# Performance work log

Hardware: AMD Instinct MI355X
Metric: run time of the kernel (lower is better)

## Reference

```python
import math
import jax, jax.numpy as jnp
from jax import lax

D_MODEL = 2048
BATCH = 4
SEQ = 4096
DEPTH = 2

GRID_W = 64
CTX_LEN = 256
ATTN_WIDTH = D_MODEL // 2
DA_HEAD_DIM = 128
DA_HEADS = ATTN_WIDTH // (2 * DA_HEAD_DIM)
SSM_WIDTH = D_MODEL // 4
SSM_GROUP = 16
SSM_GROUPS = SSM_WIDTH // SSM_GROUP
SSM_STATE = 64
FOURIER_WIDTH = D_MODEL - ATTN_WIDTH - SSM_WIDTH
FOURIER_HEADS = 4
FOURIER_GROUP = FOURIER_WIDTH // FOURIER_HEADS
MIX_WIDTH = ATTN_WIDTH + SSM_WIDTH + FOURIER_WIDTH
IN_WIDTH = 3 * ATTN_WIDTH + SSM_WIDTH + FOURIER_WIDTH
D_FF = -(-8 * D_MODEL // (3 * 256)) * 256
N_MOD = 6
Q_BLOCK = 128
ROPE_BASE = 10000.0
ROPE_PAIRS = DA_HEAD_DIM // 4
NORM_EPS = 1e-6
SUBLN_EPS = 1e-5
DT_MIN = 1e-3
DT_MAX = 1e-1
C_SCALE = 0.5


def rmsnorm(x, g, eps=NORM_EPS):
    xf = x.astype(jnp.float32)
    y = xf * lax.rsqrt(jnp.mean(xf * xf, axis=-1, keepdims=True) + eps)
    return (y * g.astype(jnp.float32)).astype(x.dtype)


def rope_tables(n_tokens):
    rows = n_tokens // GRID_W
    r = jnp.broadcast_to(jnp.arange(rows, dtype=jnp.float32)[:, None], (rows, GRID_W)).reshape(-1)
    col = jnp.broadcast_to(jnp.arange(GRID_W, dtype=jnp.float32)[None, :], (rows, GRID_W)).reshape(-1)
    inv = ROPE_BASE ** (-jnp.arange(ROPE_PAIRS, dtype=jnp.float32) / ROPE_PAIRS)
    ang = jnp.stack([r[:, None] * inv, col[:, None] * inv], axis=1)
    return jnp.cos(ang), jnp.sin(ang)


def apply_rope2d(x, cos, sin):
    b, t, h, m, d = x.shape
    xf = x.astype(jnp.float32).reshape(b, t, h, m, 2, 2, ROPE_PAIRS)
    x1, x2 = xf[..., 0, :], xf[..., 1, :]
    cs = cos[None, :, None, None]
    sn = sin[None, :, None, None]
    out = jnp.stack([x1 * cs - x2 * sn, x2 * cs + x1 * sn], axis=-2)
    return out.reshape(b, t, h, m, d).astype(x.dtype)


def diff_attend(q, k, v, lam):
    s = jnp.einsum('bqhcd,bkhcd->bhcqk', q, k).astype(jnp.float32) * (DA_HEAD_DIM ** -0.5)
    p = jax.nn.softmax(s, axis=-1)
    a = p[:, :, 0] - lam * p[:, :, 1]
    return jnp.einsum('bhqk,bkhe->bqhe', a.astype(v.dtype), v)


def diff_attention(q, k, v, qc, kc, vc, lam_q1, lam_k1, lam_q2, lam_k2, g_subln, lam_init, cos, sin, need_ctx):
    f32 = jnp.float32
    b, t = q.shape[:2]
    lam = (jnp.exp(jnp.sum(lam_q1.astype(f32) * lam_k1.astype(f32)))
           - jnp.exp(jnp.sum(lam_q2.astype(f32) * lam_k2.astype(f32))) + lam_init)
    q = apply_rope2d(q, cos, sin)
    k = apply_rope2d(k, cos, sin)
    k_all = jnp.concatenate([kc, k], axis=1)
    v_all = jnp.concatenate([vc, v], axis=1)
    nq = t // Q_BLOCK
    qb = q.reshape(b, nq, Q_BLOCK, DA_HEADS, 2, DA_HEAD_DIM).swapaxes(0, 1)
    o = lax.map(lambda blk: diff_attend(blk, k_all, v_all, lam), qb)
    o = o.swapaxes(0, 1).reshape(b, t, DA_HEADS, 2 * DA_HEAD_DIM)

    def finish(o_):
        return (rmsnorm(o_, g_subln, SUBLN_EPS) * (1.0 - lam_init)).reshape(o_.shape[0], o_.shape[1], ATTN_WIDTH)

    out = finish(o)
    out_c = finish(diff_attend(qc, kc, vc, lam)) if need_ctx else None
    return out, out_c


def _scan_combine(left, right):
    a1, b1 = left
    a2, b2 = right
    return a1 * a2, a2 * b1 + b2


def linear_recurrence(a_bar, bu, reverse):
    a_full = jnp.broadcast_to(a_bar, bu.shape)
    return lax.associative_scan(_scan_combine, (a_full, bu), reverse=reverse, axis=1)[1]


def s5_bidirectional(u, uc, a_re, a_im, log_dt, b_re, b_im, c_re, c_im, d_skip, w_glu, b_glu, need_ctx):
    f32 = jnp.float32
    bsz, t = u.shape[:2]
    ug = u.astype(f32).reshape(bsz, t, SSM_GROUPS, SSM_GROUP)
    ucg = uc.astype(f32).reshape(bsz, uc.shape[1], SSM_GROUPS, SSM_GROUP)
    dsk = d_skip.astype(f32).reshape(SSM_GROUPS, SSM_GROUP)
    y = dsk * ug
    yc = dsk * ucg if need_ctx else None
    u_cplx = ug.astype(jnp.complex64)
    uc_cplx = ucg.astype(jnp.complex64)
    for direction in range(2):
        rev = direction == 1
        lam_a = lax.complex(a_re[direction].astype(f32), a_im[direction].astype(f32))
        dt = jnp.exp(log_dt[direction].astype(f32))[:, None]
        a_bar = jnp.exp(lam_a * dt)
        b_bar = ((a_bar - 1.0) / lam_a)[:, :, None] * lax.complex(b_re[direction].astype(f32), b_im[direction].astype(f32))
        c_mat = lax.complex(c_re[direction].astype(f32), c_im[direction].astype(f32))
        h_ctx = linear_recurrence(a_bar, jnp.einsum('btgh,gph->btgp', uc_cplx, b_bar), rev)
        h0 = h_ctx[:, 0] if rev else h_ctx[:, -1]
        bu = jnp.einsum('btgh,gph->btgp', u_cplx, b_bar)
        edge = -1 if rev else 0
        bu = bu.at[:, edge].add(a_bar * h0)
        h = linear_recurrence(a_bar, bu, rev)
        y = y + jnp.real(jnp.einsum('btgp,ghp->btgh', h, c_mat))
        if need_ctx:
            yc = yc + jnp.real(jnp.einsum('btgp,ghp->btgh', h_ctx, c_mat))

    def glu(yy):
        g = jax.nn.gelu(yy.reshape(yy.shape[0], yy.shape[1], SSM_WIDTH))
        return g * jax.nn.sigmoid(g @ w_glu.astype(f32) + b_glu.astype(f32))

    out = glu(y).astype(u.dtype)
    out_c = glu(yc).astype(uc.dtype) if need_ctx else None
    return out, out_c


def fourier_mix(u, w_four, b_four):
    bsz, t = u.shape[:2]
    ug = u.astype(jnp.float32).reshape(bsz, t, FOURIER_HEADS, FOURIER_GROUP)
    mixed = jnp.real(jnp.fft.fft2(ug, axes=(1, 3), norm='ortho')).astype(u.dtype)
    out = jnp.einsum('btgc,gcd->btgd', mixed, w_four) + b_four
    return out.reshape(bsz, t, FOURIER_WIDTH)


def split_in(z):
    b, t = z.shape[:2]
    q = z[..., :ATTN_WIDTH].reshape(b, t, DA_HEADS, 2, DA_HEAD_DIM)
    k = z[..., ATTN_WIDTH:2 * ATTN_WIDTH].reshape(b, t, DA_HEADS, 2, DA_HEAD_DIM)
    v = z[..., 2 * ATTN_WIDTH:3 * ATTN_WIDTH].reshape(b, t, DA_HEADS, 2 * DA_HEAD_DIM)
    u_ssm = z[..., 3 * ATTN_WIDTH:3 * ATTN_WIDTH + SSM_WIDTH]
    u_four = z[..., 3 * ATTN_WIDTH + SSM_WIDTH:]
    return q, k, v, u_ssm, u_four


def swiglu(h, w_gate, w_up, w_down):
    return (jax.nn.silu(h @ w_gate) * (h @ w_up)) @ w_down


def setup_inputs(seed: int = 0) -> dict:
    key = jax.random.key(seed)
    ks = jax.random.split(key, 32)
    f32 = jnp.float32
    L, D, G, P, H = DEPTH, D_MODEL, SSM_GROUPS, SSM_STATE, SSM_GROUP

    def nrm(k, shape, scale):
        return jax.random.normal(k, shape, f32) * scale

    n_idx = jnp.arange(P, dtype=f32)
    return {
        'x': nrm(ks[0], (BATCH, SEQ, D), 1.0),
        'c': nrm(ks[1], (BATCH, D), 1.0),
        'ctx': nrm(ks[2], (BATCH, CTX_LEN, D), 1.0),
        'c_ctx': nrm(ks[3], (D,), 1.0),
        'w_mod': nrm(ks[4], (L, D, N_MOD * D), D ** -0.5),
        'b_mod': nrm(ks[5], (L, N_MOD * D), 0.01),
        'g_mix_pre': 1.0 + nrm(ks[6], (L, D), 0.02),
        'g_mix_post': 1.0 + nrm(ks[7], (L, D), 0.02),
        'g_ffn_pre': 1.0 + nrm(ks[8], (L, D), 0.02),
        'g_ffn_post': 1.0 + nrm(ks[9], (L, D), 0.02),
        'w_in': nrm(ks[10], (L, D, IN_WIDTH), D ** -0.5),
        'w_out': nrm(ks[11], (L, MIX_WIDTH, D), MIX_WIDTH ** -0.5),
        'lam_q1': nrm(ks[12], (L, DA_HEAD_DIM), 0.1),
        'lam_k1': nrm(ks[13], (L, DA_HEAD_DIM), 0.1),
        'lam_q2': nrm(ks[14], (L, DA_HEAD_DIM), 0.1),
        'lam_k2': nrm(ks[15], (L, DA_HEAD_DIM), 0.1),
        'g_subln': 1.0 + nrm(ks[16], (L, 2 * DA_HEAD_DIM), 0.02),
        'ssm_a_re': -0.5 + nrm(ks[17], (L, 2, G, P), 0.01),
        'ssm_a_im': math.pi * n_idx + nrm(ks[18], (L, 2, G, P), 0.01),
        'ssm_log_dt': jax.random.uniform(ks[19], (L, 2, G), f32, minval=math.log(DT_MIN), maxval=math.log(DT_MAX)),
        'ssm_b_re': nrm(ks[20], (L, 2, G, P, H), (2 * H) ** -0.5),
        'ssm_b_im': nrm(ks[21], (L, 2, G, P, H), (2 * H) ** -0.5),
        'ssm_c_re': nrm(ks[22], (L, 2, G, H, P), C_SCALE),
        'ssm_c_im': nrm(ks[23], (L, 2, G, H, P), C_SCALE),
        'ssm_d': nrm(ks[24], (L, SSM_WIDTH), 1.0),
        'w_glu': nrm(ks[25], (L, SSM_WIDTH, SSM_WIDTH), SSM_WIDTH ** -0.5),
        'b_glu': nrm(ks[26], (L, SSM_WIDTH), 0.01),
        'w_four': nrm(ks[27], (L, FOURIER_HEADS, FOURIER_GROUP, FOURIER_GROUP), FOURIER_GROUP ** -0.5),
        'b_four': nrm(ks[28], (L, FOURIER_HEADS, FOURIER_GROUP), 0.01),
        'w_gate': nrm(ks[29], (L, D, D_FF), D ** -0.5),
        'w_up': nrm(ks[30], (L, D, D_FF), D ** -0.5),
        'w_down': nrm(ks[31], (L, D_FF, D), D_FF ** -0.5),
    }


def reference(x, c, ctx, c_ctx, w_mod, b_mod, g_mix_pre, g_mix_post, g_ffn_pre, g_ffn_post, w_in, w_out,
              lam_q1, lam_k1, lam_q2, lam_k2, g_subln, ssm_a_re, ssm_a_im, ssm_log_dt, ssm_b_re, ssm_b_im,
              ssm_c_re, ssm_c_im, ssm_d, w_glu, b_glu, w_four, b_four, w_gate, w_up, w_down):
    n_tok = x.shape[1]
    cos, sin = rope_tables(n_tok)
    xl, xc = x, ctx
    for l in range(DEPTH):
        need_ctx = l < DEPTH - 1
        lam_init = 0.8 - 0.6 * math.exp(-0.3 * l)
        m = (jax.nn.silu(c) @ w_mod[l] + b_mod[l]).reshape(c.shape[0], 1, N_MOD, D_MODEL)
        mc = (jax.nn.silu(c_ctx) @ w_mod[l] + b_mod[l]).reshape(1, 1, N_MOD, D_MODEL)

        h = rmsnorm(xl, g_mix_pre[l]) * (1.0 + m[:, :, 1]) + m[:, :, 0]
        hc = rmsnorm(xc, g_mix_pre[l]) * (1.0 + mc[:, :, 1]) + mc[:, :, 0]
        q, k, v, u_ssm, u_four = split_in(h @ w_in[l])
        qc, kc, vc, uc_ssm, uc_four = split_in(hc @ w_in[l])
        att, att_c = diff_attention(q, k, v, qc, kc, vc, lam_q1[l], lam_k1[l], lam_q2[l], lam_k2[l],
                                    g_subln[l], lam_init, cos, sin, need_ctx)
        ssm, ssm_c = s5_bidirectional(u_ssm, uc_ssm, ssm_a_re[l], ssm_a_im[l], ssm_log_dt[l], ssm_b_re[l],
                                      ssm_b_im[l], ssm_c_re[l], ssm_c_im[l], ssm_d[l], w_glu[l], b_glu[l], need_ctx)
        four = fourier_mix(u_four, w_four[l], b_four[l])
        mix = jnp.concatenate([att, ssm, four], axis=-1) @ w_out[l]
        xl = xl + m[:, :, 2] * rmsnorm(mix, g_mix_post[l])

        f = swiglu(rmsnorm(xl, g_ffn_pre[l]) * (1.0 + m[:, :, 4]) + m[:, :, 3], w_gate[l], w_up[l], w_down[l])
        xl = xl + m[:, :, 5] * rmsnorm(f, g_ffn_post[l])

        if need_ctx:
            four_c = fourier_mix(uc_four, w_four[l], b_four[l])
            mix_c = jnp.concatenate([att_c, ssm_c, four_c], axis=-1) @ w_out[l]
            xc = xc + mc[:, :, 2] * rmsnorm(mix_c, g_mix_post[l])
            fc = swiglu(rmsnorm(xc, g_ffn_pre[l]) * (1.0 + mc[:, :, 4]) + mc[:, :, 3], w_gate[l], w_up[l], w_down[l])
            xc = xc + mc[:, :, 5] * rmsnorm(fc, g_ffn_post[l])
    return xl
```

## Files before the change

### kernel.hip

```cpp
#include <hip/hip_runtime.h>
#include <hip/hip_cooperative_groups.h>
#include <cstdio>
#include <cstdint>
namespace cg = cooperative_groups;

typedef unsigned short bf16_t;
using bf16x8 = __attribute__((ext_vector_type(8))) short;
using s16x4  = __attribute__((ext_vector_type(4))) short;
using f32x4  = __attribute__((ext_vector_type(4))) float;
using f32x16 = __attribute__((ext_vector_type(16))) float;
using u32x4  = __attribute__((ext_vector_type(4))) unsigned;
using u32x2  = __attribute__((ext_vector_type(2))) unsigned;
#define LAS __attribute__((address_space(3)))

constexpr int NB = 4, SEQ = 4096, CTXL = 256, TPB = SEQ + CTXL  , TT = NB * TPB  ;
constexpr int DM = 2048, NIN = 4608, DFF = 5632, NMODC = 6 * DM  ;
constexpr int NTHREADS = 512, SHM_BYTES = 131072;

constexpr size_t al256(size_t x) { return (x + 255) / 256 * 256; }
constexpr size_t OFF_X    = 0;
constexpr size_t OFF_WIN  = OFF_X + (size_t)TT * DM * 2;
constexpr size_t OFF_WOUT = OFF_WIN + (size_t)NIN * DM * 2;
constexpr size_t OFF_WGU  = OFF_WOUT + (size_t)DM * DM * 2;
constexpr size_t OFF_WD   = OFF_WGU + (size_t)2 * DFF * DM * 2;
// ... 380 lines not shown
#pragma unroll
    for (int k = 0; k < 4; ++k) { const float cr = p.ssm_c_re[ci + k], cim = p.ssm_c_im[ci + k]; const float2 w = pw[k]; v[2 * k] = cr * w.x - cim * w.y; v[2 * k + 1] = -(cr * w.y + cim * w.x); }
    u32x4 o = {cvtpk(v[0], v[1]), cvtpk(v[2], v[3]), cvtpk(v[4], v[5]), cvtpk(v[6], v[7])}; *(u32x4*)(TF + ((size_t)g * 512 + n) * 768 + 512 + d * 128 + pq * 8) = o; }
}
__device__ __forceinline__ void ssm_build_t(const Params& p, const Ctx& c, int l) {
  const float* MK = (const float*)(p.ws + OFF_MK) + (size_t)l * 32 * 2 * 32 * 256; bf16_t* TF = (bf16_t*)(p.ws + OFF_TF);
  for (long i = c.gtid; i < 32L * 512 * 32 * 2; i += c.nthr) { const int hh = (int)(i & 1), s = (int)((i >> 1) & 31), n = (int)((i >> 6) & 511), g = (int)(i >> 15), h = n & 15, t = n >> 4;
    const int lag = t - s; float v[8];
    if (lag != 0) { const float* m = MK + ((size_t)((g * 2 + (lag < 0 ? 1 : 0)) * 32 + (lag < 0 ? -lag : lag)) * 16 + h) * 16 + hh * 8;
#pragma unroll
      for (int k = 0; k < 8; ++k) v[k] = m[k]; }
    else { const float* m0 = MK + ((size_t)((g * 2) * 32) * 16 + h) * 16 + hh * 8; const float* m1 = MK + ((size_t)((g * 2 + 1) * 32) * 16 + h) * 16 + hh * 8; const float dsk = p.ssm_d[(size_t)l * 512 + g * 16 + h];
#pragma unroll
      for (int k = 0; k < 8; ++k) v[k] = m0[k] + m1[k] + ((hh * 8 + k) == h ? dsk : 0.f); }
    u32x4 o = {cvtpk(v[0], v[1]), cvtpk(v[2], v[3]), cvtpk(v[4], v[5]), cvtpk(v[6], v[7])}; *(u32x4*)(TF + ((size_t)g * 512 + n) * 768 + s * 16 + hh * 8) = o; }
}
__device__ __forceinline__ void ssm_carry(const Params& p, const Ctx& c, int l) {
  if (c.wid != 0) return;
  const float2* PW = (const float2*)(p.ws + OFF_PW) + (size_t)l * 32 * 2 * 33 * 64; const float* SB = (const float*)(p.ws + OFF_Z2 + Z2_SB); bf16_t* UG = (bf16_t*)(p.ws + OFF_Z2 + Z2_UG);
  for (int i = c.blk * 64 + c.lane; i < NB * 32 * 2 * 64; i += c.nblk * 64) { const int pp = i & 63, d = (i >> 6) & 1, g = (i >> 7) & 31, b = i >> 12;
    const float2 a32 = PW[((size_t)(g * 2 + d) * 33 + 32) * 64 + pp]; float hr = 0.f, hi = 0.f;
    const size_t rbase = (size_t)g * 768 + b * 136; const int col = (d * 64 + pp) * 2;
#pragma unroll 8
    for (int k = 0; k < 136; ++k) { const int ch = d == 0 ? k : (k < 8 ? 7 - k : 143 - k);
      const float2 s = *(const float2*)(SB + (rbase + ch) * 256 + col);
      *(unsigned*)(UG + (rbase + ch) * 768 + 512 + col) = cvtpk(hr, hi);
      const float nr = a32.x * hr - a32.y * hi + s.x, ni = a32.x * hi + a32.y * hr + s.y; hr = nr; hi = ni; } }
}

__device__ __forceinline__ void phase0a(const Params& p, const Ctx& c, float* lds) {
  for (int i = c.tid; i < 5 * DM; i += NTHREADS) { const float v = i < 4 * DM ? p.c[i] : p.c_ctx[i - 4 * DM]; lds[i] = v * sigmoidf_(v); }
  __syncthreads();
  {
    float* MP = (float*)(p.ws + OFF_MP);
    for (long it = c.gtid; it < 16 * 6144; it += c.nthr) {
      const int cq = (int)(it % 6144), ks = (int)(it / 6144); const int gc = cq * 4, l = gc / NMODC, col = gc % NMODC;
      const float* wp = p.w_mod + ((size_t)l * DM + (size_t)ks * 128) * NMODC + col;
      f32x4 a[5] = {};
#pragma unroll 8
      for (int k = 0; k < 128; ++k) { const f32x4 w = *(const f32x4*)(wp + (size_t)k * NMODC);
#pragma unroll
        for (int v = 0; v < 5; ++v) a[v] += w * lds[v * DM + ks * 128 + k]; }
#pragma unroll
      for (int v = 0; v < 5; ++v) *(f32x4*)(MP + ((size_t)ks * 5 + v) * 24576 + gc) = a[v];
    }
  }
  __syncthreads();
  {
    float* rc = (float*)(p.ws + OFF_ROPE); float* rs = rc + 64 * 32;
    for (long i = c.gtid; i < 64 * 32; i += c.nthr) { const int pos = (int)(i >> 5), pp = (int)(i & 31);
      const float inv = (float)exp2(-(double)pp / 32.0 * 13.287712379549449); float s, cc; my_sincos((float)pos * inv, s, cc); rc[i] = cc; rs[i] = s; }
  }
  {
    bf16_t* DL = (bf16_t*)(p.ws + OFF_DFTL);
    for (long i = c.gtid; i < 2L * 4096 * 512; i += c.nthr) { const int part = (int)(i >> 21), k = (int)((i >> 9) & 4095), t0 = (int)(i & 511) * 8; float v[8];
#pragma unroll
      for (int j = 0; j < 8; ++j) { const float ph = (float)((k * (t0 + j)) & 4095) * (1.f / 4096.f); v[j] = (part ? __builtin_amdgcn_sinf(ph) : __builtin_amdgcn_cosf(ph)) * (1.f / 64.f); }
      u32x4 w = {cvtpk(v[0], v[1]), cvtpk(v[2], v[3]), cvtpk(v[4], v[5]), cvtpk(v[6], v[7])}; *(u32x4*)(DL + i * 8) = w; }
    bf16_t* DC = (bf16_t*)(p.ws + OFF_DFTC);
    for (long i = c.gtid; i < 2L * 256 * 32; i += c.nthr) { const int part = (int)(i >> 13), k = (int)((i >> 5) & 255), t0 = (int)(i & 31) * 8; float v[8];
#pragma unroll
      for (int j = 0; j < 8; ++j) { const float ph = (float)((k * (t0 + j)) & 255) * (1.f / 256.f); v[j] = (part ? __builtin_amdgcn_sinf(ph) : __builtin_amdgcn_cosf(ph)) * (1.f / 16.f); }
      u32x4 w = {cvtpk(v[0], v[1]), cvtpk(v[2], v[3]), cvtpk(v[4], v[5]), cvtpk(v[6], v[7])}; *(u32x4*)(DC + i * 8) = w; }
  }
  {
    float* W = (float*)(p.ws + OFF_WCS);
    for (long i = c.gtid; i < 2L * 2 * 4 * 128 * 128; i += c.nthr) { const int d = (int)(i & 127), cc = (int)((i >> 7) & 127), g = (int)((i >> 14) & 3), cs = (int)((i >> 16) & 1), l = (int)(i >> 17);
      const float* wf = p.w_four + ((size_t)(l * 4 + g) * 128) * 128 + d; float a = 0.f;
      for (int j = 0; j < 128; ++j) { const float ph = (float)((j * cc) & 127) * (1.f / 128.f); a += (cs ? __builtin_amdgcn_sinf(ph) : __builtin_amdgcn_cosf(ph)) * wf[(size_t)j * 128]; }
      W[i] = a * 0.08838834764831845f; }
  }
}

__device__ __forceinline__ void reduce_mod(const Params& p, const Ctx& c) {
  const float* MP = (const float*)(p.ws + OFF_MP); float* MOD = (float*)(p.ws + OFF_MOD);
  for (long o = c.gtid; o < 5L * 24576; o += c.nthr) { const int v = (int)(o / 24576), gc = (int)(o % 24576), l = gc / NMODC, col = gc % NMODC;
    float a = p.b_mod[gc];
#pragma unroll
    for (int ks = 0; ks < 16; ++ks) a += MP[((size_t)ks * 5 + v) * 24576 + gc];
    MOD[(size_t)(l * 5 + v) * NMODC + col] = a; }
}

__device__ __forceinline__ void prenorm_row(const f32x4 (&x)[8], float rinv, const float* g, const float* sc, const float* sh, bf16_t* dst, int lane) {
#pragma unroll
  for (int i = 0; i < 8; ++i) { const int col = (lane + 64 * i) * 4; const f32x4 gg = *(const f32x4*)(g + col), s1 = *(const f32x4*)(sc + col), s0 = *(const f32x4*)(sh + col);
    const f32x4 y = (x[i] * rinv * gg) * (s1 + 1.f) + s0; u32x2 o = {cvtpk(y[0], y[1]), cvtpk(y[2], y[3])}; *(u32x2*)(dst + col) = o; }
}
__device__ __forceinline__ float sumsq8(const f32x4 (&x)[8]) { float s = 0.f;
#pragma unroll
  for (int i = 0; i < 8; ++i) s += x[i][0] * x[i][0] + x[i][1] * x[i][1] + x[i][2] * x[i][2] + x[i][3] * x[i][3];
  return wave_sum(s); }

typedef _Float16 h16x4 __attribute__((ext_vector_type(4)));
__device__ __forceinline__ f32x4 ldx(const _Float16* p) { const h16x4 h = *(const h16x4*)p; return __builtin_convertvector(h, f32x4); }
__device__ __forceinline__ void stx(_Float16* p, f32x4 v) { *(h16x4*)p = __builtin_convertvector(v, h16x4); }
__device__ __forceinline__ const float* xrow_src(const Params& p, int l, int b, int t, int row) {
  const float* base = t < CTXL ? p.ctx : p.x; const size_t off = t < CTXL ? ((size_t)b * CTXL + t) * DM : ((size_t)b * SEQ + (t - CTXL)) * DM; return base + off;
}
__device__ __forceinline__ void phase_prenorm(const Params& p, const Ctx& c, int l) {
  bf16_t* Hn = (bf16_t*)(p.ws + OFF_HN);
  for (int row = c.gwave; row < TT; row += c.nwave) { const int b = row / TPB, t = row % TPB, v = t < CTXL ? 4 : b;
    f32x4 x[8]; const f32x4* xr = (const f32x4*)xrow_src(p, l, b, t, row);
#pragma unroll
    for (int i = 0; i < 8; ++i) x[i] = xr[c.lane + 64 * i];
    const float rinv = rsqrtf(sumsq8(x) * (1.f / DM) + 1e-6f);
    prenorm_row(x, rinv, p.g_mix_pre + (size_t)l * DM, modp(p, l, v, 1), modp(p, l, v, 0), Hn + (size_t)row * DM, c.lane); }
}
__device__ __forceinline__ void phase_postmix(const Params& p, const Ctx& c, int l, bool last) {
  _Float16* X = (_Float16*)(p.ws + OFF_X); const bf16_t* MIX = (const bf16_t*)(p.ws + OFF_Z1); bf16_t* Hn = (bf16_t*)(p.ws + OFF_HN);
  for (int row = c.gwave; row < TT; row += c.nwave) { const int b = row / TPB, t = row % TPB, v = t < CTXL ? 4 : b; if (last && t < CTXL) continue;
    f32x4 m[8], x[8]; const u32x2* mr = (const u32x2*)(MIX + (size_t)row * DM); _Float16* xr = X + (size_t)row * DM; const f32x4* xs = (const f32x4*)xrow_src(p, 0, b, t, row);
    if (t < CTXL) { const u32x2* sl = (const u32x2*)(p.ws + OFF_Z2) + ((size_t)b * CTXL + t) * (DM / 4);
#pragma unroll
      for (int i = 0; i < 8; ++i) { m[i] = (f32x4){0.f, 0.f, 0.f, 0.f}; x[i] = xs[c.lane + 64 * i]; }
      for (int s = 0; s < 8; ++s) {
#pragma unroll
// ... 45 lines not shown
    if (it < nmain + nextra) { const int j = it - nmain; u.pm = (j / 10) * 17; u.pn = 4 + (j % 10); return true; }
    return false;
  }
  __device__ __forceinline__ const char* pA(const gm::Unit& u) const { return A + (size_t)u.pm * strA; }
  __device__ __forceinline__ const char* pB(const gm::Unit& u) const { return B + (size_t)u.pn * strB; }
};

struct EpiIn {
  bf16_t *Qb, *Kb, *Vb, *UG, *PT; const float *rc, *rs;
  __device__ __forceinline__ void operator()(const Acc& acc, const gm::Unit& u, int wr, int wc, int fr, int fq) const {
    const int pm = u.pm, pn = u.pn; const bool isctx = (pm % 17) == 0; const int brow = pm * 256;
#pragma unroll
    for (int ai = 0; ai < 2; ++ai)
#pragma unroll
      for (int m = 0; m < 4; ++m) { const int row = brow + ai * 128 + wr * 64 + m * 16 + fr;
        if (pn < 8) { bf16_t* dst = Qb + (size_t)(pn >> 2) * TT * 1024 + (size_t)row * 1024 + (pn & 3) * 256 + wc * 32 + fq * 4;
          f32x4 cs = {1.f, 1.f, 1.f, 1.f}, sn = {0.f, 0.f, 0.f, 0.f};
          if (!isctx) { const int tl = (row % TPB) - CTXL; const int pos = (wc >> 1) ? (tl & 63) : (tl >> 6); const int p0 = (wc & 1) * 16 + fq * 4;
            cs = *(const f32x4*)(rc + pos * 32 + p0); sn = *(const f32x4*)(rs + pos * 32 + p0); }
#pragma unroll
          for (int bj = 0; bj < 2; ++bj) { const f32x4 v1 = acc[ai][bj][m][0], v2 = acc[ai][bj][m][1]; const f32x4 o1 = v1 * cs - v2 * sn, o2 = v2 * cs + v1 * sn;
            u32x2 w1 = {cvtpk(o1[0], o1[1]), cvtpk(o1[2], o1[3])}, w2 = {cvtpk(o2[0], o2[1]), cvtpk(o2[2], o2[3])};
            *(u32x2*)(dst + bj * 128) = w1; *(u32x2*)(dst + bj * 128 + 16) = w2; } }
        else if (pn < 12) { bf16_t* dst = Vb + (size_t)row * 1024 + (pn - 8) * 256 + wc * 32 + fq * 4;
#pragma unroll
          for (int bj = 0; bj < 2; ++bj)
#pragma unroll
            for (int n = 0; n < 2; ++n) { const f32x4 v = acc[ai][bj][m][n]; u32x2 w = {cvtpk(v[0], v[1]), cvtpk(v[2], v[3])}; *(u32x2*)(dst + bj * 128 + n * 16) = w; } }
        else if (pn < 14) { const int b = row / TPB, t = row % TPB; bf16_t* dst = UG + ((size_t)(b * 136 + (t >> 5))) * 768 + (t & 31) * 16 + ((fq * 4) & 15);
#pragma unroll
          for (int bj = 0; bj < 2; ++bj)
#pragma unroll
            for (int n = 0; n < 2; ++n) { const int g = ((pn - 12) * 256 + bj * 128 + wc * 32 + n * 16 + fq * 4) >> 4; const f32x4 v = acc[ai][bj][m][n];
              u32x2 w = {cvtpk(v[0], v[1]), cvtpk(v[2], v[3])}; *(u32x2*)(dst + (size_t)g * 768 * 768) = w; } }
        else {
          const int b = pm / 17, tt = pm % 17, part = (pn - 14) >> 1; const size_t cb = (size_t)(part * NB + b) * 512 + (pn & 1) * 256; const size_t ld = tt == 0 ? 256 : 4096;
          bf16_t* dstm = PT + (tt == 0 ? (size_t)2 * NB * 512 * 4096 + cb * 256 : cb * 4096 + (size_t)(tt - 1) * 256) + ai * 128 + wr * 64 + m * 16 + fr;
#pragma unroll
          for (int bj = 0; bj < 2; ++bj)
#pragma unroll
            for (int n = 0; n < 2; ++n) { const f32x4 v = acc[ai][bj][m][n]; const unsigned w0 = cvtpk(v[0], v[1]), w1 = cvtpk(v[2], v[3]); bf16_t* d = dstm + (size_t)(bj * 128 + wc * 32 + n * 16 + fq * 4) * ld;
              d[0] = (bf16_t)(w0 & 0xffff); d[ld] = (bf16_t)(w0 >> 16); d[2 * ld] = (bf16_t)(w1 & 0xffff); d[3 * ld] = (bf16_t)(w1 >> 16); } } }
  }
};
__device__ __forceinline__ void phase_gemm_in(const Params& p, const Ctx& c, int l, LAS unsigned char* lds) {
  SchedMN S; S.A = p.ws + OFF_HN; S.B = p.ws + OFF_WIN; S.strA = (size_t)256 * DM * 2; S.strB = (size_t)256 * DM * 2; S.blk = c.blk; S.nblk = c.nblk;
  S.nM = l == 0 ? 68 : 64; S.latonly = l == 0 ? 0 : 1;
  { S.nN = 18; S.pn0 = 0; S.nextra = l == 0 ? 0 : 40;
    EpiIn E; E.PT = (bf16_t*)(p.ws + OFF_Z2 + Z2_CAT); E.Qb = (bf16_t*)(p.ws + OFF_Z1 + Z1_Q); E.Kb = (bf16_t*)(p.ws + OFF_Z1 + Z1_K); E.Vb = (bf16_t*)(p.ws + OFF_Z1 + Z1_V); E.UG = (bf16_t*)(p.ws + OFF_Z2 + Z2_UG);
    E.rc = (const float*)(p.ws + OFF_ROPE); E.rs = E.rc + 64 * 32;
    gm::gemm_phase<true>(lds, DM, DM, DM, S, E); }
}

template <int LAT> struct SchedFour {
  const bf16_t *DM_, *PT; int blk, nblk;
  __device__ __forceinline__ bool next(int i, gm::Unit& u) const { const int it = i * nblk + blk; if (it >= (LAT ? 256 : 16)) return false; u.pm = it; u.pn = 0; return true; }
  __device__ __forceinline__ const char* pA(const gm::Unit& u) const { const int it = u.pm;
    if (LAT) { const int kt = it & 15, part = (it >> 5) & 1; return (const char*)(DM_ + ((size_t)part * 4096 + kt * 256) * 4096); }
    const int part = (it >> 1) & 1; return (const char*)(DM_ + (size_t)part * 256 * 256); }
  __device__ __forceinline__ const char* pB(const gm::Unit& u) const { const int it = u.pm;
    if (LAT) { const int nt_ = (it >> 4) & 1, part = (it >> 5) & 1, b = it >> 6; return (const char*)(PT + ((size_t)(part * NB + b) * 512 + nt_ * 256) * 4096); }
    const int nt_ = it & 1, part = (it >> 1) & 1, b = it >> 2; return (const char*)(PT + (size_t)2 * NB * 512 * 4096 + ((size_t)(part * NB + b) * 512 + nt_ * 256) * 256); }
};
template <int LAT> struct EpiFour {
  float *FC, *FS;
  __device__ __forceinline__ void operator()(const Acc& acc, const gm::Unit& u, int wr, int wc, int fr, int fq) const { const int it = u.pm; int kt, nt_, part, b, toff;
    if (LAT) { kt = it & 15; nt_ = (it >> 4) & 1; part = (it >> 5) & 1; b = it >> 6; toff = CTXL; } else { kt = 0; nt_ = it & 1; part = (it >> 1) & 1; b = it >> 2; toff = 0; }
    float* dst = FC + (size_t)part * TT * 512 + ((size_t)b * TPB + toff + kt * 256) * 512 + nt_ * 256 + wc * 32 + fq * 4;
#pragma unroll
    for (int ai = 0; ai < 2; ++ai)
#pragma unroll
      for (int m = 0; m < 4; ++m) { float* dr = dst + (size_t)(ai * 128 + wr * 64 + m * 16 + fr) * 512;
#pragma unroll
        for (int bj = 0; bj < 2; ++bj)
#pragma unroll
          for (int n = 0; n < 2; ++n) *(f32x4*)(dr + bj * 128 + n * 16) = acc[ai][bj][m][n]; }
  }
};
__device__ __forceinline__ void phase_fourier(const Params& p, const Ctx& c, int l, LAS unsigned char* lds) {
  const bf16_t* PT = (const bf16_t*)(p.ws + OFF_Z2 + Z2_CAT);
  float* FC = (float*)(p.ws + OFF_Z2 + Z2_FC); float* FS = (float*)(p.ws + OFF_Z2 + Z2_FS);
  { const SchedFour<1> S{(const bf16_t*)(p.ws + OFF_DFTL), PT, c.blk, c.nblk}; const EpiFour<1> E{FC, FS}; gm::gemm_phase<true>(lds, 4096, 4096, 4096, S, E); }
  if (l == 0) { const SchedFour<0> S{(const bf16_t*)(p.ws + OFF_DFTC), PT, c.blk, c.nblk}; const EpiFour<0> E{FC, FS}; gm::gemm_phase<true>(lds, 256, 256, 256, S, E); }
}

struct SchedSsmS { const char *UG, *EM; int blk, nblk;
  __device__ __forceinline__ bool next(int i, gm::Unit& u) const { const int it = i * nblk + blk; if (it >= 96) return false; u.pm = it; u.pn = 0; return true; }
  __device__ __forceinline__ const char* pA(const gm::Unit& u) const { const int g = u.pm / 3, pm = u.pm % 3; return UG + ((size_t)g * 768 + pm * 256) * 768 * 2; }
  __device__ __forceinline__ const char* pB(const gm::Unit& u) const { const int g = u.pm / 3; return EM + (size_t)g * 256 * 512 * 2; } };
struct EpiSsmS { float* SB;
  __device__ __forceinline__ void operator()(const Acc& acc, const gm::Unit& u, int wr, int wc, int fr, int fq) const { const int g = u.pm / 3, pm = u.pm % 3;
#pragma unroll
    for (int ai = 0; ai < 2; ++ai)
#pragma unroll
      for (int m = 0; m < 4; ++m) { const int r = pm * 256 + ai * 128 + wr * 64 + m * 16 + fr; if (r >= 544) continue; float* dr = SB + ((size_t)g * 768 + r) * 256 + wc * 32 + fq * 4;
#pragma unroll
        for (int bj = 0; bj < 2; ++bj)
#pragma unroll
          for (int n = 0; n < 2; ++n) *(f32x4*)(dr + bj * 128 + n * 16) = acc[ai][bj][m][n]; }
  } };
__device__ __forceinline__ void phase_ssm_states(const Params& p, const Ctx& c, LAS unsigned char* lds) {
  const SchedSsmS S{p.ws + OFF_Z2 + Z2_UG, p.ws + OFF_EM, c.blk, c.nblk}; const EpiSsmS E{(float*)(p.ws + OFF_Z2 + Z2_SB)};
  gm::gemm_phase<true>(lds, 768, 512, 512, S, E);
}
struct SchedSsmY { const char *UG, *TF; int blk, nblk;
  __device__ __forceinline__ bool next(int i, gm::Unit& u) const { const int it = i * nblk + blk; if (it >= 192) return false; u.pm = it >> 1; u.pn = it & 1; return true; }
  __device__ __forceinline__ const char* pA(const gm::Unit& u) const { const int g = u.pm / 3, pm = u.pm % 3; return UG + ((size_t)g * 768 + pm * 256) * 768 * 2; }
  __device__ __forceinline__ const char* pB(const gm::Unit& u) const { const int g = u.pm / 3; return TF + ((size_t)g * 512 + u.pn * 256) * 768 * 2; } };
struct EpiSsmY { bf16_t* Gg; int last;
  __device__ __forceinline__ void operator()(const Acc& acc, const gm::Unit& u, int wr, int wc, int fr, int fq) const { const int g = u.pm / 3, pm = u.pm % 3;
#pragma unroll
    for (int ai = 0; ai < 2; ++ai)
#pragma unroll
      for (int m = 0; m < 4; ++m) { const int r = pm * 256 + ai * 128 + wr * 64 + m * 16 + fr; if (r >= 544) continue; const int b = r / 136, ch = r % 136; if (last && ch < 8) continue;
        bf16_t* dr = Gg + ((size_t)b * TPB + ch * 32) * 512 + g * 16 + ((fq * 4) & 15);
#pragma unroll
        for (int bj = 0; bj < 2; ++bj)
#pragma unroll
          for (int n = 0; n < 2; ++n) { const int t = (u.pn * 256 + bj * 128 + wc * 32 + n * 16 + fq * 4) >> 4; const f32x4 y = acc[ai][bj][m][n];
            u32x2 w = {cvtpk(gelu_tanh(y[0]), gelu_tanh(y[1])), cvtpk(gelu_tanh(y[2]), gelu_tanh(y[3]))}; *(u32x2*)(dr + (size_t)t * 512) = w; } }
  } };
__device__ __forceinline__ void phase_ssm_y(const Params& p, const Ctx& c, bool last, LAS unsigned char* lds) {
  const SchedSsmY S{p.ws + OFF_Z2 + Z2_UG, p.ws + OFF_TF, c.blk, c.nblk}; const EpiSsmY E{(bf16_t*)(p.ws + OFF_Z2 + Z2_GG), last ? 1 : 0};
  gm::gemm_phase<true>(lds, 768, 768, 768, S, E);
}

struct EpiGlu {
  const bf16_t* Gg; bf16_t* Cat; const float* bg;
  __device__ __forceinline__ void operator()(const Acc& acc, const gm::Unit& u, int wr, int wc, int fr, int fq) const { const int pm = u.pm, pn = u.pn;
#pragma unroll
    for (int ai = 0; ai < 2; ++ai)
#pragma unroll
      for (int m = 0; m < 4; ++m) { const int row = pm * 256 + ai * 128 + wr * 64 + m * 16 + fr;
#pragma unroll
        for (int bj = 0; bj < 2; ++bj)
#pragma unroll
// ... 39 lines not shown
#pragma unroll
        for (int bj = 0; bj < 2; ++bj)
#pragma unroll
          for (int n = 0; n < 2; ++n) { const f32x4 v = acc[ai][bj][m][n]; u32x2 w = {cvtpk(v[0], v[1]), cvtpk(v[2], v[3])}; *(u32x2*)(dr + bj * 128 + n * 16) = w; } }
  } };
template <int KK, int NSPLIT>
__device__ __forceinline__ void phase_gemm_f32out(const Params& p, const Ctx& c, bool last, const char* A, const char* W, char* outp, char* slab, LAS unsigned char* lds) {
  SchedMN S; S.A = A; S.B = W; S.strA = (size_t)256 * KK * 2; S.strB = (size_t)256 * KK * 2; S.blk = c.blk; S.nblk = c.nblk;
  S.nM = 64; S.latonly = 1; S.nN = 8; S.pn0 = 0; S.nextra = 0;
  EpiF32 E; E.O = (bf16_t*)outp;
  gm::gemm_phase<true>(lds, KK, KK, KK, S, E);
  if (!last) { const SchedSplit S2{A, W, (size_t)256 * KK * 2, (size_t)256 * KK * 2, (size_t)(KK / NSPLIT) * 2, 32 * NSPLIT, c.blk, c.nblk}; const EpiAcc E2{(bf16_t*)slab};
    gm::gemm_phase<true>(lds, KK, KK, KK / NSPLIT, S2, E2); }
}

struct EpiGU {
  bf16_t* ACT;
  __device__ __forceinline__ void operator()(const Acc& acc, const gm::Unit& u, int wr, int wc, int fr, int fq) const {
    bf16_t* dst = ACT + (size_t)u.pm * 256 * DFF + u.pn * 128 + wc * 32 + fq * 4;
#pragma unroll
    for (int ai = 0; ai < 2; ++ai)
#pragma unroll
      for (int m = 0; m < 4; ++m) { bf16_t* dr = dst + (size_t)(ai * 128 + wr * 64 + m * 16 + fr) * DFF;
#pragma unroll
        for (int n = 0; n < 2; ++n) { const f32x4 g = acc[ai][0][m][n], uu = acc[ai][1][m][n];
          u32x2 w = {cvtpk(g[0] * sigmoidf_(g[0]) * uu[0], g[1] * sigmoidf_(g[1]) * uu[1]), cvtpk(g[2] * sigmoidf_(g[2]) * uu[2], g[3] * sigmoidf_(g[3]) * uu[3])};
          *(u32x2*)(dr + n * 16) = w; } }
  }
};
__device__ __forceinline__ void phase_gemm_gu(const Params& p, const Ctx& c, bool last, LAS unsigned char* lds) {
  SchedMN S; S.A = p.ws + OFF_HN; S.B = p.ws + OFF_WGU; S.strA = (size_t)256 * DM * 2; S.strB = (size_t)256 * DM * 2; S.blk = c.blk; S.nblk = c.nblk;
  S.nM = last ? 64 : 68; S.latonly = last ? 1 : 0; S.nN = 44; S.pn0 = 0; S.nextra = 0;
  EpiGU E; E.ACT = (bf16_t*)(p.ws + OFF_Z2);
  gm::gemm_phase<true>(lds, DM, DM, DM, S, E);
}

__device__ __forceinline__ void phase_attn(const Params& p, const Ctx& c, int l, char* lds) {
  const bf16_t* Qb = (const bf16_t*)(p.ws + OFF_Z1 + Z1_Q); const bf16_t* Kb = (const bf16_t*)(p.ws + OFF_Z1 + Z1_K); const bf16_t* Vb = (const bf16_t*)(p.ws + OFF_Z1 + Z1_V);
  bf16_t* O = (bf16_t*)(p.ws + OFF_HN);
  const int ntot = (l == 0) ? 512 + 32 : 512;
  for (int v = c.blk; v < ntot; v += c.nblk) {
    int combo, qb, seq;
    if (v < 512) { const int rd = v >> 8, w = v & 255; combo = rd * 16 + (w & 7) * 2 + ((w >> 3) >> 4); qb = 1 + ((w >> 3) & 15); seq = TPB; }
    else { combo = v - 512; qb = 0; seq = CTXL; }
    const int mp = combo & 1, h = (combo >> 1) & 3, b = combo >> 3;
    const size_t r0 = (size_t)b * TPB;
    at::body(Qb + (r0 + qb * 256) * 1024 + (h * 2 + mp) * 128, Kb + r0 * 1024 + (h * 2 + mp) * 128, Vb + r0 * 1024 + h * 256,
             O + (r0 + qb * 256) * DM + (h * 2 + mp) * 256, seq, lds);
  }
}

__device__ __forceinline__ void phase_combine(const Params& p, const Ctx& c, int l, bool last) {
  const bf16_t* O = (const bf16_t*)(p.ws + OFF_HN); bf16_t* Cat = (bf16_t*)(p.ws + OFF_Z2 + Z2_CAT);
  const float* FC = (const float*)(p.ws + OFF_Z2 + Z2_FC); const float* FS = (const float*)(p.ws + OFF_Z2 + Z2_FS);
  const float lam_init = 0.8f - 0.6f * expf(-0.3f * (float)l);
  float lam;
  { const float a1 = p.lam_q1[l * 128 + c.lane] * p.lam_k1[l * 128 + c.lane] + p.lam_q1[l * 128 + 64 + c.lane] * p.lam_k1[l * 128 + 64 + c.lane];
    const float a2 = p.lam_q2[l * 128 + c.lane] * p.lam_k2[l * 128 + c.lane] + p.lam_q2[l * 128 + 64 + c.lane] * p.lam_k2[l * 128 + 64 + c.lane];
    lam = expf(wave_sum(a1)) - expf(wave_sum(a2)) + lam_init; }
  const f32x4 gs = *(const f32x4*)(p.g_subln + (size_t)l * 256 + c.lane * 4);
  for (int row = c.gwave; row < TT; row += c.nwave) { const int t = row % TPB; if (last && t < CTXL) continue;
    const bf16_t* orow = O + (size_t)row * DM; bf16_t* crow_ = Cat + (size_t)row * DM;
#pragma unroll
    for (int h = 0; h < 4; ++h) { const u32x2 a = *(const u32x2*)(orow + (h * 2) * 256 + c.lane * 4), bq = *(const u32x2*)(orow + (h * 2 + 1) * 256 + c.lane * 4);
      f32x4 o; o[0] = __uint_as_float(a[0] << 16) - lam * __uint_as_float(bq[0] << 16); o[1] = __uint_as_float(a[0] & 0xffff0000u) - lam * __uint_as_float(bq[0] & 0xffff0000u);
      o[2] = __uint_as_float(a[1] << 16) - lam * __uint_as_float(bq[1] << 16); o[3] = __uint_as_float(a[1] & 0xffff0000u) - lam * __uint_as_float(bq[1] & 0xffff0000u);
      const float ss = wave_sum(o[0] * o[0] + o[1] * o[1] + o[2] * o[2] + o[3] * o[3]); const float r = rsqrtf(ss * (1.f / 256.f) + 1e-5f) * (1.f - lam_init);
      o = o * r * gs; u32x2 w = {cvtpk(o[0], o[1]), cvtpk(o[2], o[3])}; *(u32x2*)(crow_ + h * 256 + c.lane * 4) = w; }
#pragma unroll
    for (int q = 0; q < 2; ++q) { const int col = q * 256 + c.lane * 4; const size_t o5 = (size_t)row * 512 + col;
      const f32x4 f = *(const f32x4*)(FC + o5) - *(const f32x4*)(FS + o5) + *(const f32x4*)(p.b_four + (size_t)l * 512 + col);
      u32x2 wf = {cvtpk(f[0], f[1]), cvtpk(f[2], f[3])}; *(u32x2*)(crow_ + 1536 + col) = wf; }
  }
}


#define XB_TMO      128
#define XB_XCNT(j)  (256  + 64 * (j))
#define XB_XSUB(j)  (1280 + 64 * (j))
#define XB_XGEN(j)  (2304 + 64 * (j))
#define XB_TOP      3328
#define XB_TOPGEN   3392
#define XCD_BAR_WORDS 3456
#define XB_SPIN_CAP (1u << 18)
__device__ __forceinline__ unsigned xb_ld(unsigned* p)              { return __hip_atomic_load(p, __ATOMIC_RELAXED, __HIP_MEMORY_SCOPE_AGENT); }
__device__ __forceinline__ unsigned xb_add(unsigned* p, unsigned v) { return __hip_atomic_fetch_add(p, v, __ATOMIC_RELAXED, __HIP_MEMORY_SCOPE_AGENT); }
__device__ __forceinline__ unsigned xb_xcc_id() { return (unsigned)__builtin_amdgcn_s_getreg((3 << 11) | 20) & 0xFu; }
#define XB_SPIN(cond, bar) do { unsigned _sp = 0; while (cond) { __builtin_amdgcn_s_sleep(1); \
    if ((++_sp & 255u) == 0u) { if (xb_ld(&(bar)[XB_TMO])) break; if (_sp > XB_SPIN_CAP) { atomicAdd(&(bar)[XB_TMO], 1u); break; } } } } while (0)
struct XcdBarrier { unsigned* bar; unsigned x; volatile LAS unsigned* st; };
__device__ __forceinline__ XcdBarrier xcd_barrier_post(unsigned* bar, volatile LAS unsigned* st) {
  XcdBarrier b; b.bar = bar; b.x = xb_xcc_id(); b.st = st;
  if (threadIdx.x == 0) (void)xb_add(&bar[XB_XCNT(b.x)], 1u);
  return b;
}
__device__ __forceinline__ void xcd_barrier_complete(unsigned* bar, unsigned x, unsigned& nloc, unsigned& nx) {
  const unsigned G = gridDim.x * gridDim.y * gridDim.z;
  unsigned sum, cnt, mine, sp = 0u;
  for (;;) {
    sum = 0u; cnt = 0u; mine = 0u;
#pragma unroll
    for (unsigned j = 0; j < 16; ++j) { const unsigned c = xb_ld(&bar[XB_XCNT(j)]); sum += c; cnt += (c > 0u) ? 1u : 0u; mine = (j == x) ? c : mine; }
    if (sum == G) break;
    __builtin_amdgcn_s_sleep(1);
    if ((++sp & 255u) == 0u) { if (xb_ld(&bar[XB_TMO])) break; if (sp > XB_SPIN_CAP) { atomicAdd(&bar[XB_TMO], 1u); break; } }
  }
  nloc = mine > 0u ? mine : 1u; nx = cnt > 0u ? cnt : 1u;
}
__device__ __forceinline__ void xcd_barrier(const XcdBarrier& b) {
  asm volatile("s_waitcnt vmcnt(0)" ::: "memory");
  __syncthreads();
  if (threadIdx.x == 0) {
    unsigned* bar = b.bar;
    __builtin_amdgcn_s_waitcnt(0);
    unsigned nloc = b.st[0], nx = b.st[1];
    if (nloc == 0u) { xcd_barrier_complete(bar, b.x, nloc, nx); b.st[0] = nloc; b.st[1] = nx; }
    const unsigned old = xb_add(&bar[XB_XSUB(b.x)], 1u);
    const unsigned gen = old / nloc;
    if (old + 1u == (gen + 1u) * nloc) {
      __builtin_amdgcn_fence(__ATOMIC_RELEASE, "agent");
      asm volatile("s_waitcnt vmcnt(0)" ::: "memory");
      const unsigned og = xb_add(&bar[XB_TOP], 1u);
      const unsigned tg = og / nx;
      if (og + 1u == (tg + 1u) * nx) xb_add(&bar[XB_TOPGEN], 1u);
      else XB_SPIN(xb_ld(&bar[XB_TOPGEN]) == tg, bar);
      __builtin_amdgcn_fence(__ATOMIC_ACQUIRE, "agent");
      xb_add(&bar[XB_XGEN(b.x)], 1u);
      asm volatile("s_waitcnt vmcnt(0)" ::: "memory");
    } else {
      XB_SPIN(xb_ld(&bar[XB_XGEN(b.x)]) == gen, bar);
      __builtin_amdgcn_fence(__ATOMIC_ACQUIRE, "agent");
      asm volatile("s_waitcnt vmcnt(0)" ::: "memory");
    }
  }
  __syncthreads();
}

__global__ void __launch_bounds__(NTHREADS) mega(Params p_arg) {
  extern __shared__ __attribute__((aligned(16))) char shm[];
  __shared__ uint4 xb_words;
  cg::grid_group grid = cg::this_grid();
  typedef const __attribute__((address_space(4))) Params* KP;
  KP kp = (KP)__builtin_amdgcn_kernarg_segment_ptr();
  unsigned* bar = (unsigned*)(p_arg.ws + OFF_BAR);
  if (threadIdx.x == 0) xb_words = make_uint4(0u, 0u, 0u, 0u);
  if (p_arg.out == nullptr) grid.sync();
  if (threadIdx.x == 0) (void)xb_add(bar + XB_XCNT(xb_xcc_id()), 1u);
  __syncthreads();
  Ctx c;
#define RECTX() do { asm volatile("" : "+s"(kp)); int t_ = threadIdx.x; asm volatile("" : "+v"(t_)); int b_ = blockIdx.x; asm volatile("" : "+s"(b_)); \
    c.tid = t_; c.wid = t_ >> 6; c.lane = t_ & 63; c.blk = b_; c.nblk = gridDim.x; c.gwave = c.blk * 8 + c.wid; c.nwave = c.nblk * 8; \
    c.gtid = (long)c.blk * NTHREADS + c.tid; c.nthr = (long)c.nblk * NTHREADS; } while (0)
  RECTX();
  LAS unsigned char* gshm = (LAS unsigned char*)shm; float* fl = (float*)shm;

#define PP (*(const Params*)kp)
#define GSYNC() do { RECTX(); XcdBarrier xb_; xb_.bar = (unsigned*)(kp->ws + OFF_BAR); xb_.x = xb_xcc_id(); xb_.st = (volatile LAS unsigned*)&xb_words; xcd_barrier(xb_); } while (0)
  phase0a(PP, c, fl);
  RECTX(); ssm_tables(PP, c);
  RECTX(); convert_weights(PP, c, 0, fl);
  GSYNC();
  RECTX(); reduce_mod(PP, c);
  RECTX(); fold_four(PP, c, 0, fl);
  RECTX(); ssm_build_mef(PP, c, 0);
  GSYNC();
  RECTX(); ssm_build_t(PP, c, 0);
  RECTX(); phase_prenorm(PP, c, 0);
  GSYNC();
  for (int l = 0; l < 2; ++l) {
    const bool last = (l == 1);
    RECTX(); phase_gemm_in(PP, c, l, gshm);
    GSYNC();
    RECTX(); phase_fourier(PP, c, l, gshm);
    RECTX(); phase_ssm_states(PP, c, gshm);
    GSYNC();
    RECTX(); ssm_carry(PP, c, l);
    RECTX(); phase_attn(PP, c, l, shm);
    GSYNC();
    RECTX(); phase_ssm_y(PP, c, last, gshm);
    RECTX(); phase_combine(PP, c, l, last);
    GSYNC();
    RECTX(); phase_glu(PP, c, l, last, gshm);
    GSYNC();
    RECTX(); phase_gemm_f32out<DM, 8>(PP, c, last, kp->ws + OFF_Z2 + Z2_CAT, kp->ws + OFF_WOUT, kp->ws + OFF_Z1, kp->ws + OFF_Z2, gshm);
    GSYNC();
    if (!last) { RECTX(); ssm_build_mef(PP, c, 1); }
    RECTX(); phase_postmix(PP, c, l, last);
    GSYNC();
    RECTX(); phase_gemm_gu(PP, c, last, gshm);
    GSYNC();
    RECTX(); phase_gemm_f32out<DFF, 11>(PP, c, last, kp->ws + OFF_Z2, kp->ws + OFF_WD, kp->ws + OFF_Z1 + (size_t)TT * DM * 2, kp->ws + OFF_Z1, gshm);
    GSYNC();
    if (!last) { RECTX(); ssm_build_t(PP, c, 1); }
    RECTX(); phase_postffn(PP, c, l, last);
    if (!last) { RECTX(); convert_weights(PP, c, 1, fl); RECTX(); fold_four(PP, c, 1, fl); GSYNC(); }
  }
}

extern "C" void kernel_launch(void* const* d_in, const int* in_sizes, int n_in, void* d_out, int out_size, void* d_ws, size_t ws_size,
                              hipStream_t stream) {
  static int grid_blocks = 0;
  if (!grid_blocks) {
    (void)hipFuncSetAttribute((const void*)mega, hipFuncAttributeMaxDynamicSharedMemorySize, SHM_BYTES);
    int dev = 0, cus = 0, per_cu = 0;
    (void)hipGetDevice(&dev);
    (void)hipDeviceGetAttribute(&cus, hipDeviceAttributeMultiprocessorCount, dev);
    (void)hipOccupancyMaxActiveBlocksPerMultiprocessor(&per_cu, mega, NTHREADS, SHM_BYTES);
    if (per_cu < 1) per_cu = 1;
    grid_blocks = cus;
  }
  if (n_in != 32 || ws_size < WS_NEED) { fprintf(stderr, "kernel_launch: bad n_in %d or ws %zu < %zu\n", n_in, ws_size, WS_NEED); return; }
  Params p{};
  const float** f = (const float**)&p;
  for (int i = 0; i < 32; ++i) f[i] = (const float*)d_in[i];
  p.out = (float*)d_out; p.ws = (char*)d_ws;
  (void)hipMemsetAsync((char*)d_ws + OFF_BAR, 0, 16384, stream);
  void* args[] = {&p};
  hipError_t e = hipLaunchCooperativeKernel((void*)mega, dim3(grid_blocks), dim3(NTHREADS), args, SHM_BYTES, stream);
  if (e != hipSuccess) fprintf(stderr, "cooperative launch failed: %s (grid %d)\n", hipGetErrorString(e), grid_blocks);
}
```

Measured before the change: 5.306 ms.

## Replace dense 4096-point DFT GEMM with Cooley-Tukey 16x256 two-stage factorization

The dense 4096x4096 DFT matrix multiply for latent Fourier mixing becomes a two-stage decomposition. A scalar radix-16 butterfly stage with twiddle factors writes packed bf16 intermediates, then a 256-point DFT GEMM uses a small shared table. The second stage is moved after the GLU phase, and its epilogue adds the bias and writes bf16 straight into the concat buffer, so the FC/FS fp32 buffers and the combine-phase readback go away. This cuts DFT FLOPs and table memory, but adds a strided, non-MFMA first stage and one more bf16 rounding of the intermediates.

Result: faster. 5.131 ms (-3.3%).

```diff
diff --git a/kernel.hip b/kernel.hip
--- a/kernel.hip
+++ b/kernel.hip
@@ -456,16 +456,11 @@
       const float inv = (float)exp2(-(double)pp / 32.0 * 13.287712379549449); float s, cc; my_sincos((float)pos * inv, s, cc); rc[i] = cc; rs[i] = s; }
   }
   {
-    bf16_t* DL = (bf16_t*)(p.ws + OFF_DFTL);
-    for (long i = c.gtid; i < 2L * 4096 * 512; i += c.nthr) { const int part = (int)(i >> 21), k = (int)((i >> 9) & 4095), t0 = (int)(i & 511) * 8; float v[8];
-#pragma unroll
-      for (int j = 0; j < 8; ++j) { const float ph = (float)((k * (t0 + j)) & 4095) * (1.f / 4096.f); v[j] = (part ? __builtin_amdgcn_sinf(ph) : __builtin_amdgcn_cosf(ph)) * (1.f / 64.f); }
-      u32x4 w = {cvtpk(v[0], v[1]), cvtpk(v[2], v[3]), cvtpk(v[4], v[5]), cvtpk(v[6], v[7])}; *(u32x4*)(DL + i * 8) = w; }
-    bf16_t* DC = (bf16_t*)(p.ws + OFF_DFTC);
-    for (long i = c.gtid; i < 2L * 256 * 32; i += c.nthr) { const int part = (int)(i >> 13), k = (int)((i >> 5) & 255), t0 = (int)(i & 31) * 8; float v[8];
+    bf16_t* DB = (bf16_t*)(p.ws + OFF_DFTC);
+    for (long i = c.gtid; i < 256L * 64; i += c.nthr) { const int k = (int)(i >> 6), c0 = (int)(i & 63) * 8, part = c0 >> 8, t0 = c0 & 255; float v[8];
 #pragma unroll
       for (int j = 0; j < 8; ++j) { const float ph = (float)((k * (t0 + j)) & 255) * (1.f / 256.f); v[j] = (part ? __builtin_amdgcn_sinf(ph) : __builtin_amdgcn_cosf(ph)) * (1.f / 16.f); }
-      u32x4 w = {cvtpk(v[0], v[1]), cvtpk(v[2], v[3]), cvtpk(v[4], v[5]), cvtpk(v[6], v[7])}; *(u32x4*)(DC + i * 8) = w; }
+      u32x4 w = {cvtpk(v[0], v[1]), cvtpk(v[2], v[3]), cvtpk(v[4], v[5]), cvtpk(v[6], v[7])}; *(u32x4*)(DB + i * 8) = w; }
   }
   {
     float* W = (float*)(p.ws + OFF_WCS);
@@ -617,36 +612,48 @@
     gm::gemm_phase<true>(lds, DM, DM, DM, S, E); }
 }
 
-template <int LAT> struct SchedFour {
-  const bf16_t *DM_, *PT; int blk, nblk;
-  __device__ __forceinline__ bool next(int i, gm::Unit& u) const { const int it = i * nblk + blk; if (it >= (LAT ? 256 : 16)) return false; u.pm = it; u.pn = 0; return true; }
-  __device__ __forceinline__ const char* pA(const gm::Unit& u) const { const int it = u.pm;
-    if (LAT) { const int kt = it & 15, part = (it >> 5) & 1; return (const char*)(DM_ + ((size_t)part * 4096 + kt * 256) * 4096); }
-    const int part = (it >> 1) & 1; return (const char*)(DM_ + (size_t)part * 256 * 256); }
-  __device__ __forceinline__ const char* pB(const gm::Unit& u) const { const int it = u.pm;
-    if (LAT) { const int nt_ = (it >> 4) & 1, part = (it >> 5) & 1, b = it >> 6; return (const char*)(PT + ((size_t)(part * NB + b) * 512 + nt_ * 256) * 4096); }
-    const int nt_ = it & 1, part = (it >> 1) & 1, b = it >> 2; return (const char*)(PT + (size_t)2 * NB * 512 * 4096 + ((size_t)(part * NB + b) * 512 + nt_ * 256) * 256); }
-};
-template <int LAT> struct EpiFour {
-  float *FC, *FS;
-  __device__ __forceinline__ void operator()(const Acc& acc, const gm::Unit& u, int wr, int wc, int fr, int fq) const { const int it = u.pm; int kt, nt_, part, b, toff;
-    if (LAT) { kt = it & 15; nt_ = (it >> 4) & 1; part = (it >> 5) & 1; b = it >> 6; toff = CTXL; } else { kt = 0; nt_ = it & 1; part = (it >> 1) & 1; b = it >> 2; toff = 0; }
-    float* dst = FC + (size_t)part * TT * 512 + ((size_t)b * TPB + toff + kt * 256) * 512 + nt_ * 256 + wc * 32 + fq * 4;
+__device__ __forceinline__ void fourier_stage_a(const Params& p, const Ctx& c, int l) {
+  const bf16_t* PT = (const bf16_t*)(p.ws + OFF_Z2 + Z2_CAT); bf16_t* Y = (bf16_t*)(p.ws + OFF_Z2 + Z2_FC);
+  constexpr float C16[16] = {1.f, 0.92387953251f, 0.70710678119f, 0.38268343237f, 0.f, -0.38268343237f, -0.70710678119f, -0.92387953251f, -1.f, -0.92387953251f, -0.70710678119f, -0.38268343237f, 0.f, 0.38268343237f, 0.70710678119f, 0.92387953251f};
+  constexpr float S16[16] = {0.f, 0.38268343237f, 0.70710678119f, 0.92387953251f, 1.f, 0.92387953251f, 0.70710678119f, 0.38268343237f, 0.f, -0.38268343237f, -0.70710678119f, -0.92387953251f, -1.f, -0.92387953251f, -0.70710678119f, -0.38268343237f};
+  for (long i = c.gtid; i < (long)NB * 512 * 256; i += c.nthr) { const int t2 = (int)(i & 255), ch = (int)((i >> 8) & 511), b = (int)(i >> 17);
+    const bf16_t* Pb = PT + ((size_t)(0 * NB + b) * 512 + ch) * 4096 + t2; const bf16_t* Qb = PT + ((size_t)(1 * NB + b) * 512 + ch) * 4096 + t2;
+    float zr[16], zq[16];
+#pragma unroll
+    for (int t1 = 0; t1 < 16; ++t1) { zr[t1] = bf2f(Pb[256 * t1]); zq[t1] = bf2f(Qb[256 * t1]); }
+    bf16_t* Yo = Y + ((size_t)(b * 16) * 512 + ch) * 512 + t2;
+#pragma unroll
+    for (int k1 = 0; k1 < 16; ++k1) { float ar = 0.f, ai = 0.f;
+#pragma unroll
+      for (int t1 = 0; t1 < 16; ++t1) { const float cc = C16[(k1 * t1) & 15], ss = S16[(k1 * t1) & 15]; ar += zr[t1] * cc - zq[t1] * ss; ai -= zr[t1] * ss + zq[t1] * cc; }
+      const float ph = (float)(k1 * t2) * (1.f / 4096.f), ct = __builtin_amdgcn_cosf(ph), st = __builtin_amdgcn_sinf(ph);
+      const float yr = (ar * ct + ai * st) * 0.25f, yi = (ai * ct - ar * st) * 0.25f;
+      bf16_t* yo = Yo + (size_t)k1 * 512 * 512; const unsigned w = cvtpk(yr, yi); yo[0] = (bf16_t)(w & 0xffff); yo[256] = (bf16_t)(w >> 16); } }
+  if (l == 0) {
+    const bf16_t* PC = PT + (size_t)2 * NB * 512 * 4096;
+    for (long i = c.gtid; i < (long)NB * 512 * 64; i += c.nthr) { const int t0 = (int)(i & 31) * 8, ri = (int)((i >> 5) & 1), ch = (int)((i >> 6) & 511), b = (int)(i >> 15);
+      u32x4 w = *(const u32x4*)(PC + ((size_t)(ri * NB + b) * 512 + ch) * 256 + t0); if (ri) { w[0] ^= 0x80008000u; w[1] ^= 0x80008000u; w[2] ^= 0x80008000u; w[3] ^= 0x80008000u; }
+      *(u32x4*)(Y + ((size_t)32768 + b * 512 + ch) * 512 + ri * 256 + t0) = w; } }
+}
+struct SchedFB { const char *DB, *Y; int nunits, blk, nblk;
+  __device__ __forceinline__ bool next(int i, gm::Unit& u) const { const int it = i * nblk + blk; if (it >= nunits) return false; u.pm = it; u.pn = 0; return true; }
+  __device__ __forceinline__ const char* pA(const gm::Unit&) const { return DB; }
+  __device__ __forceinline__ const char* pB(const gm::Unit& u) const { const int it = u.pm; const size_t row = it < 128 ? (size_t)it * 256 : (size_t)32768 + (it - 128) * 256; return Y + row * 1024; } };
+struct EpiFB { bf16_t* Cat; const float* bf;
+  __device__ __forceinline__ void operator()(const Acc& acc, const gm::Unit& u, int wr, int wc, int fr, int fq) const { const int it = u.pm;
+    int b, tok0, tstride, chb; if (it < 128) { b = it >> 5; const int pn = it & 31; tok0 = CTXL + (pn >> 1); tstride = 16; chb = (pn & 1) * 256; } else { const int j = it - 128; b = j >> 1; tok0 = 0; tstride = 1; chb = (j & 1) * 256; }
 #pragma unroll
     for (int ai = 0; ai < 2; ++ai)
 #pragma unroll
-      for (int m = 0; m < 4; ++m) { float* dr = dst + (size_t)(ai * 128 + wr * 64 + m * 16 + fr) * 512;
+      for (int m = 0; m < 4; ++m) { const int k2 = ai * 128 + wr * 64 + m * 16 + fr; bf16_t* dr = Cat + ((size_t)b * TPB + tok0 + tstride * k2) * DM + 1536 + chb + wc * 32 + fq * 4;
 #pragma unroll
         for (int bj = 0; bj < 2; ++bj)
 #pragma unroll
-          for (int n = 0; n < 2; ++n) *(f32x4*)(dr + bj * 128 + n * 16) = acc[ai][bj][m][n]; }
-  }
-};
-__device__ __forceinline__ void phase_fourier(const Params& p, const Ctx& c, int l, LAS unsigned char* lds) {
-  const bf16_t* PT = (const bf16_t*)(p.ws + OFF_Z2 + Z2_CAT);
-  float* FC = (float*)(p.ws + OFF_Z2 + Z2_FC); float* FS = (float*)(p.ws + OFF_Z2 + Z2_FS);
-  { const SchedFour<1> S{(const bf16_t*)(p.ws + OFF_DFTL), PT, c.blk, c.nblk}; const EpiFour<1> E{FC, FS}; gm::gemm_phase<true>(lds, 4096, 4096, 4096, S, E); }
-  if (l == 0) { const SchedFour<0> S{(const bf16_t*)(p.ws + OFF_DFTC), PT, c.blk, c.nblk}; const EpiFour<0> E{FC, FS}; gm::gemm_phase<true>(lds, 256, 256, 256, S, E); }
+          for (int n = 0; n < 2; ++n) { const f32x4 v = acc[ai][bj][m][n] + *(const f32x4*)(bf + chb + bj * 128 + wc * 32 + n * 16 + fq * 4); u32x2 w = {cvtpk(v[0], v[1]), cvtpk(v[2], v[3])}; *(u32x2*)(dr + bj * 128 + n * 16) = w; } }
+  } };
+__device__ __forceinline__ void fourier_stage_b(const Params& p, const Ctx& c, int l, LAS unsigned char* lds) {
+  const SchedFB S{p.ws + OFF_DFTC, p.ws + OFF_Z2 + Z2_FC, l == 0 ? 136 : 128, c.blk, c.nblk}; const EpiFB E{(bf16_t*)(p.ws + OFF_Z2 + Z2_CAT), p.b_four + (size_t)l * 512};
+  gm::gemm_phase<true>(lds, 512, 512, 512, S, E);
 }
 
 struct SchedSsmS { const char *UG, *EM; int blk, nblk;
@@ -792,7 +799,6 @@
 
 __device__ __forceinline__ void phase_combine(const Params& p, const Ctx& c, int l, bool last) {
   const bf16_t* O = (const bf16_t*)(p.ws + OFF_HN); bf16_t* Cat = (bf16_t*)(p.ws + OFF_Z2 + Z2_CAT);
-  const float* FC = (const float*)(p.ws + OFF_Z2 + Z2_FC); const float* FS = (const float*)(p.ws + OFF_Z2 + Z2_FS);
   const float lam_init = 0.8f - 0.6f * expf(-0.3f * (float)l);
   float lam;
   { const float a1 = p.lam_q1[l * 128 + c.lane] * p.lam_k1[l * 128 + c.lane] + p.lam_q1[l * 128 + 64 + c.lane] * p.lam_k1[l * 128 + 64 + c.lane];
@@ -807,10 +813,6 @@
       o[2] = __uint_as_float(a[1] << 16) - lam * __uint_as_float(bq[1] << 16); o[3] = __uint_as_float(a[1] & 0xffff0000u) - lam * __uint_as_float(bq[1] & 0xffff0000u);
       const float ss = wave_sum(o[0] * o[0] + o[1] * o[1] + o[2] * o[2] + o[3] * o[3]); const float r = rsqrtf(ss * (1.f / 256.f) + 1e-5f) * (1.f - lam_init);
       o = o * r * gs; u32x2 w = {cvtpk(o[0], o[1]), cvtpk(o[2], o[3])}; *(u32x2*)(crow_ + h * 256 + c.lane * 4) = w; }
-#pragma unroll
-    for (int q = 0; q < 2; ++q) { const int col = q * 256 + c.lane * 4; const size_t o5 = (size_t)row * 512 + col;
-      const f32x4 f = *(const f32x4*)(FC + o5) - *(const f32x4*)(FS + o5) + *(const f32x4*)(p.b_four + (size_t)l * 512 + col);
-      u32x2 wf = {cvtpk(f[0], f[1]), cvtpk(f[2], f[3])}; *(u32x2*)(crow_ + 1536 + col) = wf; }
   }
 }
 
@@ -911,7 +913,7 @@
     const bool last = (l == 1);
     RECTX(); phase_gemm_in(PP, c, l, gshm);
     GSYNC();
-    RECTX(); phase_fourier(PP, c, l, gshm);
+    RECTX(); fourier_stage_a(PP, c, l);
     RECTX(); phase_ssm_states(PP, c, gshm);
     GSYNC();
     RECTX(); ssm_carry(PP, c, l);
@@ -921,6 +923,7 @@
     RECTX(); phase_combine(PP, c, l, last);
     GSYNC();
     RECTX(); phase_glu(PP, c, l, last, gshm);
+    RECTX(); fourier_stage_b(PP, c, l, gshm);
     GSYNC();
     RECTX(); phase_gemm_f32out<DM, 8>(PP, c, last, kp->ws + OFF_Z2 + Z2_CAT, kp->ws + OFF_WOUT, kp->ws + OFF_Z1, kp->ws + OFF_Z2, gshm);
     GSYNC();
```
